# Optimization experiments

Hardware: AMD Instinct MI355X
Metric: run time of the kernel (lower is better)

## Reference

```python
"""One inference step of a 1-layer hybrid streaming encoder (parallel head groups).

Layer: x += W_out [DiffAttn(h) ; ConformerConv(h)],  h = RMSNorm(x)  (one combined input projection W_in)
       x += relu(RMSNorm(x) W_up)^2 W_down;  final RMSNorm.
Frames are grouped in chunks of CHUNK=64; every mixer is chunk-causal.

Inputs:
  x_prompt   (BATCH, SEQ, D_MODEL)            first SEQ frames of BATCH new streams (positions 0..SEQ-1)
  x_sample   (DEC_BATCH, DEC_SEQ, D_MODEL)    next frames of DEC_BATCH running streams (positions PAST_LEN..)
  cache_k    (DEPTH, DEC_BATCH, PAST_LEN, N_HEADS_A, 2*HEAD_DIM_A)   [k1 | k2] rows of the differential attention
  cache_v    (DEPTH, DEC_BATCH, PAST_LEN, N_HEADS_A, V_DIM_A)
  state_conv (DEPTH, DEC_BATCH, CONV_WIDTH-1, WIDTH_B)               last GLU outputs feeding the depthwise conv
  weights (see setup_inputs)
Returns the tuple
  (y_prompt  (BATCH, SEQ, D_MODEL),
   y_sample  (DEC_BATCH, DEC_SEQ, D_MODEL),
   k_prompt  (DEPTH, BATCH, SEQ, N_HEADS_A, 2*HEAD_DIM_A),
   v_prompt  (DEPTH, BATCH, SEQ, N_HEADS_A, V_DIM_A),
   conv_prompt (DEPTH, BATCH, CONV_WIDTH-1, WIDTH_B),
   k_sample  (DEPTH, DEC_BATCH, DEC_SEQ, N_HEADS_A, 2*HEAD_DIM_A),
   v_sample  (DEPTH, DEC_BATCH, DEC_SEQ, N_HEADS_A, V_DIM_A),
   conv_sample (DEPTH, DEC_BATCH, CONV_WIDTH-1, WIDTH_B))
"""
import math
import jax, jax.numpy as jnp
from jax import lax

D_MODEL = 1024
BATCH = 16
SEQ = 2048
DEPTH = 1
DEC_BATCH = 32
DEC_SEQ = 32
PAST_LEN = 2048

CHUNK = 64
Q_BLOCK = 128
N_HEADS_A = D_MODEL // 256
HEAD_DIM_A = 64
V_DIM_A = 2 * HEAD_DIM_A
QK_WIDTH = N_HEADS_A * 2 * HEAD_DIM_A
WIDTH_A = N_HEADS_A * V_DIM_A
WIDTH_B = D_MODEL - WIDTH_A
A_COLS = 2 * QK_WIDTH + WIDTH_A
IN_COLS = A_COLS + 2 * WIDTH_B
CONV_WIDTH = 31
CONV_PAD = CONV_WIDTH - 1
D_FF = 4 * D_MODEL
N_BUCKETS = 32
MAX_DISTANCE = 128
EPS = 1e-6
NEG_INF = -1e30


def _rms_norm(x, g):
    xf = x.astype(jnp.float32)
    y = xf * lax.rsqrt(jnp.mean(xf * xf, axis=-1, keepdims=True) + EPS)
    return (y * g.astype(jnp.float32)).astype(x.dtype)


def _layer_norm(x, g, b):
    xf = x.astype(jnp.float32)
    mu = jnp.mean(xf, axis=-1, keepdims=True)
    var = jnp.mean(jnp.square(xf - mu), axis=-1, keepdims=True)
    y = (xf - mu) * lax.rsqrt(var + EPS)
    return (y * g.astype(jnp.float32) + b.astype(jnp.float32)).astype(x.dtype)


def _rel_bucket(rel):
    half = N_BUCKETS // 2
    max_exact = half // 2
    n = -rel
    ret = jnp.where(n < 0, half, 0)
    n = jnp.abs(n)
    nf = jnp.maximum(n, 1).astype(jnp.float32)
    large = max_exact + (jnp.log(nf / max_exact) / math.log(MAX_DISTANCE / max_exact)
                         * (half - max_exact)).astype(jnp.int32)
    large = jnp.minimum(large, half - 1)
    return ret + jnp.where(n < max_exact, n, large)


def _diff_attention(q, k, v, past_len, rel_bias, lam, subln_g, lam_init):
    B, T = q.shape[0], q.shape[1]
    n_keys = k.shape[1]
    scale = HEAD_DIM_A ** -0.5
    qh = q.reshape(B, T, N_HEADS_A, 2, HEAD_DIM_A) * scale
    kh = k.reshape(B, n_keys, N_HEADS_A, 2, HEAD_DIM_A)
    outs = []
    for start in range(0, T, Q_BLOCK):
        stop = min(start + Q_BLOCK, T)
        k_end = past_len + stop
        q_pos = past_len + jnp.arange(start, stop)
        k_pos = jnp.arange(k_end)
        bias = rel_bias[_rel_bucket(k_pos[None, :] - q_pos[:, None])]
        bias = jnp.transpose(bias, (2, 0, 1)).astype(jnp.float32)
        mask = (k_pos[None, :] // CHUNK) <= (q_pos[:, None] // CHUNK)
        s = jnp.einsum('bqhmd,bkhmd->bhmqk', qh[:, start:stop], kh[:, :k_end]).astype(jnp.float32)
        s = jnp.where(mask, s + bias[None, :, None], NEG_INF)
        p = jax.nn.softmax(s, axis=-1)
        attn = p[:, :, 0] - lam * p[:, :, 1]
        outs.append(jnp.einsum('bhqk,bkhd->bqhd', attn.astype(v.dtype), v[:, :k_end]))
    o = jnp.concatenate(outs, axis=1)
    o = _rms_norm(o, subln_g) * (1.0 - lam_init)
    return o.reshape(B, T, WIDTH_A)


def _causal_depthwise_conv(u_full, w_dw, b_dw):
    y = lax.conv_general_dilated(u_full, w_dw[:, None, :].astype(u_full.dtype), window_strides=(1,),
                                 padding='VALID', dimension_numbers=('NWC', 'WIO', 'NWC'),
                                 feature_group_count=WIDTH_B)
    return y + b_dw


def _layer(x, past_k, past_v, conv_prefix, rel_bias, lam_init, ln1_g, w_in, lq1, lk1, lq2, lk2,
           subln_g, w_dw, b_dw, cln_g, cln_b, w_out, ln2_g, w_up, w_down):
    B, T, _ = x.shape
    h = _rms_norm(x, ln1_g)
    proj = h @ w_in
    q = proj[..., :QK_WIDTH].reshape(B, T, N_HEADS_A, 2 * HEAD_DIM_A)
    k = proj[..., QK_WIDTH:2 * QK_WIDTH].reshape(B, T, N_HEADS_A, 2 * HEAD_DIM_A)
    v = proj[..., 2 * QK_WIDTH:A_COLS].reshape(B, T, N_HEADS_A, V_DIM_A)
    u = proj[..., A_COLS:A_COLS + WIDTH_B] * jax.nn.sigmoid(proj[..., A_COLS + WIDTH_B:])
    if past_k is None:
        past_len, k_all, v_all = 0, k, v
    else:
        past_len = past_k.shape[1]
        k_all = jnp.concatenate([past_k, k], axis=1)
        v_all = jnp.concatenate([past_v, v], axis=1)
    f32 = jnp.float32
    lam = (jnp.exp(jnp.sum(lq1.astype(f32) * lk1.astype(f32)))
           - jnp.exp(jnp.sum(lq2.astype(f32) * lk2.astype(f32))) + lam_init)
    a = _diff_attention(q, k_all, v_all, past_len, rel_bias, lam, subln_g, lam_init)
    u_full = jnp.concatenate([conv_prefix.astype(u.dtype), u], axis=1)
    c = _layer_norm(_causal_depthwise_conv(u_full, w_dw, b_dw), cln_g, cln_b)
    c = c * jax.nn.sigmoid(c)
    x = x + jnp.concatenate([a, c], axis=-1) @ w_out
    h2 = _rms_norm(x, ln2_g)
    x = x + jnp.square(jax.nn.relu(h2 @ w_up)) @ w_down
    return x, k, v, u_full[:, -CONV_PAD:]


def setup_inputs(seed: int = 0) -> dict:
    key = jax.random.key(seed)
    ks = jax.random.split(key, 24)
    n = jax.random.normal
    f = jnp.float32
    H = N_HEADS_A
    return {
        'x_prompt': n(ks[0], (BATCH, SEQ, D_MODEL), f),
        'x_sample': n(ks[1], (DEC_BATCH, DEC_SEQ, D_MODEL), f),
        'cache_k': n(ks[2], (DEPTH, DEC_BATCH, PAST_LEN, H, 2 * HEAD_DIM_A), f),
        'cache_v': n(ks[3], (DEPTH, DEC_BATCH, PAST_LEN, H, V_DIM_A), f),
        'state_conv': 0.5 * n(ks[4], (DEPTH, DEC_BATCH, CONV_PAD, WIDTH_B), f),
        'rel_bias': 0.5 * n(ks[5], (N_BUCKETS, H), f),
        'ln1_g': 1.0 + 0.05 * n(ks[6], (DEPTH, D_MODEL), f),
        'w_in': n(ks[7], (DEPTH, D_MODEL, IN_COLS), f) * D_MODEL ** -0.5,
        'lambda_q1': 0.1 * n(ks[8], (DEPTH, HEAD_DIM_A), f),
        'lambda_k1': 0.1 * n(ks[9], (DEPTH, HEAD_DIM_A), f),
        'lambda_q2': 0.1 * n(ks[10], (DEPTH, HEAD_DIM_A), f),
        'lambda_k2': 0.1 * n(ks[11], (DEPTH, HEAD_DIM_A), f),
        'subln_g': 1.0 + 0.05 * n(ks[12], (DEPTH, V_DIM_A), f),
        'w_dw': n(ks[13], (DEPTH, CONV_WIDTH, WIDTH_B), f) * CONV_WIDTH ** -0.5,
        'b_dw': 0.02 * n(ks[14], (DEPTH, WIDTH_B), f),
        'conv_ln_g': 1.0 + 0.05 * n(ks[15], (DEPTH, WIDTH_B), f),
        'conv_ln_b': 0.02 * n(ks[16], (DEPTH, WIDTH_B), f),
        'w_out': n(ks[17], (DEPTH, WIDTH_A + WIDTH_B, D_MODEL), f) * (WIDTH_A + WIDTH_B) ** -0.5,
        'ln2_g': 1.0 + 0.05 * n(ks[18], (DEPTH, D_MODEL), f),
        'w_up': n(ks[19], (DEPTH, D_MODEL, D_FF), f) * D_MODEL ** -0.5,
        'w_down': n(ks[20], (DEPTH, D_FF, D_MODEL), f) * D_FF ** -0.5,
        'ln_f_g': 1.0 + 0.05 * n(ks[21], (D_MODEL,), f),
    }


def reference(x_prompt, x_sample, cache_k, cache_v, state_conv, rel_bias, ln1_g, w_in,
              lambda_q1, lambda_k1, lambda_q2, lambda_k2, subln_g, w_dw, b_dw, conv_ln_g,
              conv_ln_b, w_out, ln2_g, w_up, w_down, ln_f_g):
    yp, ys = x_prompt, x_sample
    kp, vp, cp, ksm, vsm, csm = [], [], [], [], [], []
    for l in range(DEPTH):
        lam_init = 0.8 - 0.6 * math.exp(-0.3 * l)
        wts = (ln1_g[l], w_in[l], lambda_q1[l], lambda_k1[l], lambda_q2[l], lambda_k2[l],
               subln_g[l], w_dw[l], b_dw[l], conv_ln_g[l], conv_ln_b[l], w_out[l], ln2_g[l],
               w_up[l], w_down[l])
        zero_prefix = jnp.zeros((yp.shape[0], CONV_PAD, WIDTH_B), yp.dtype)
        yp, k1, v1, c1 = _layer(yp, None, None, zero_prefix, rel_bias, lam_init, *wts)
        ys, k2, v2, c2 = _layer(ys, cache_k[l], cache_v[l], state_conv[l], rel_bias, lam_init, *wts)
        kp.append(k1); vp.append(v1); cp.append(c1)
        ksm.append(k2); vsm.append(v2); csm.append(c2)
    yp = _rms_norm(yp, ln_f_g)
    ys = _rms_norm(ys, ln_f_g)
    return (yp, ys, jnp.stack(kp), jnp.stack(vp), jnp.stack(cp), jnp.stack(ksm), jnp.stack(vsm), jnp.stack(csm))
```

## Files before the change

kernel.hip:

```cpp
#include <hip/hip_runtime.h>
#include <hip/hip_bf16.h>
#include <cstdio>
#include <cstdint>
#include <cmath>
namespace pg8 {
#define PG8_LAS __attribute__((address_space(3)))
typedef unsigned short bf16_t;
typedef short bf16x8 __attribute__((ext_vector_type(8)));
typedef float f32x4 __attribute__((ext_vector_type(4)));
typedef unsigned u32x4 __attribute__((ext_vector_type(4)));
constexpr int BM = 256, BK = 64, HALF = 128, HTB = HALF * BK * 2  , STAGE_BYTES = 8 * HTB, NXCD = 8, WGM = 8;

__host__ __device__ __forceinline__ int lds_byte(int r, int c) { const int st = (r >> 4) * 2 + (c >> 5), rr = r & 15, cc = c & 31, ob = rr * 64 + cc * 2; return st * 1024 + (ob ^ (((ob >> 9) & 1) << 5)); }
__host__ __device__ __forceinline__ void stage_rc(int b, int& R, int& C) { const int st = b / 1024, sb = b % 1024, swz = sb ^ (((sb >> 9) & 1) << 5); R = (st >> 1) * 16 + swz / 64; C = (st & 1) * 32 + (swz % 64) / 2; }
__host__ __device__ __forceinline__ int perm32(int rho) { const int n = rho >> 4, i = rho & 15; return 8 * (i >> 2) + 4 * n + (i & 3); }

struct Unit { int pm, pn; };
struct Gemm { const bf16_t* A; const bf16_t* Bt; int M, N, K; };

struct StaticOrder {
    int nM, nN, nwg, G, c;
    __host__ __device__ void init(int M, int N, int G_, int c_) { nM = M / BM; nN = N / BM; nwg = nM * nN; G = G_; c = c_; }
    __host__ __device__ bool next(int i, Unit& u) const {
        const long L = (long)i * G + c; if (L >= nwg) return false;
// ... 19 lines not shown
    __device__ __forceinline__ void operator()(const f32x4 (&acc)[2][2][4][2], const Unit& u, int wr, int wc, int fr, int fq) const {
        const int pn = u.pn; const bool sample = u.pm >= PROMPT_ROWS / BM;
        const int row0 = u.pm * BM + wr * 64 + fr, cl = wc * 32 + 8 * fq;
        if (pn < 2) {
#pragma unroll
            for (int ai = 0; ai < 2; ++ai)
#pragma unroll
                for (int m = 0; m < 4; ++m) { bf16_t* rp = Q + (size_t)(row0 + ai * HALF + m * 16) * 512 + pn * 256 + cl;
#pragma unroll
                    for (int bj = 0; bj < 2; ++bj) *(u32x4*)(rp + bj * HALF) = pack8(acc[ai][bj][m][0] * qscale, acc[ai][bj][m][1] * qscale); }
        } else if (pn < 6) {
            const bool isV = pn >= 4; const int c0 = (pn & 1) * 256 + cl;
#pragma unroll
            for (int ai = 0; ai < 2; ++ai)
#pragma unroll
                for (int m = 0; m < 4; ++m) { const int R = row0 + ai * HALF + m * 16; bf16_t* bp; float* fp;
                    if (!sample) { bp = (isV ? Vp : Kp) + (size_t)R * 512 + c0; fp = (isV ? ovp : okp) + (size_t)R * 512 + c0; }
                    else { const int s = R - PROMPT_ROWS, b = s >> 5, t = s & 31; bp = (isV ? Vc : Kc) + (size_t)(b * KC_ROWS + 2048 + t) * 512 + c0; fp = (isV ? ovs : oks) + (size_t)s * 512 + c0; }
#pragma unroll
                    for (int bj = 0; bj < 2; ++bj) { const f32x4 v0 = acc[ai][bj][m][0], v1 = acc[ai][bj][m][1];
                        *(u32x4*)(bp + bj * HALF) = pack8(v0, v1); *(f32x4*)(fp + bj * HALF) = v0; *(f32x4*)(fp + bj * HALF + 4) = v1; } }
        } else {
            const int c0 = (pn - 6) * 128 + cl;
#pragma unroll
            for (int ai = 0; ai < 2; ++ai)
#pragma unroll
                for (int m = 0; m < 4; ++m) { const int R = row0 + ai * HALF + m * 16; f32x4 o0, o1;
#pragma unroll
                    for (int i = 0; i < 4; ++i) { o0[i] = acc[ai][0][m][0][i] * sigmoidf_fast(acc[ai][1][m][0][i]); o1[i] = acc[ai][0][m][1][i] * sigmoidf_fast(acc[ai][1][m][1][i]); }
                    *(u32x4*)(U + (size_t)R * 512 + c0) = pack8(o0, o1); }
        }
    }
};
struct EpiResF32 {
    static constexpr bool PERM = false, AFTER_DRAIN = false;
    const float* resP; const float* resS; float* out;
    __device__ __forceinline__ void operator()(const f32x4 (&acc)[2][2][4][2], const Unit& u, int wr, int wc, int fr, int fq) const {
        const int row0 = u.pm * BM + wr * 64 + fr, col0 = u.pn * BM + wc * 32 + 4 * fq;
        const float* rbase = (u.pm >= PROMPT_ROWS / BM) ? resS - (size_t)PROMPT_ROWS * 1024 : resP;
#pragma unroll
        for (int ai = 0; ai < 2; ++ai)
#pragma unroll
            for (int m = 0; m < 4; ++m) { const size_t off = (size_t)(row0 + ai * HALF + m * 16) * 1024 + col0;
#pragma unroll
                for (int bj = 0; bj < 2; ++bj)
#pragma unroll
                    for (int n = 0; n < 2; ++n) { const f32x4 r = *(const f32x4*)(rbase + off + bj * HALF + n * 16); *(f32x4*)(out + off + bj * HALF + n * 16) = r + acc[ai][bj][m][n]; } }
    }
};
struct EpiRelu2 {
    static constexpr bool PERM = true, AFTER_DRAIN = false;
    bf16_t* O; int ldc;
    __device__ __forceinline__ void operator()(const f32x4 (&acc)[2][2][4][2], const Unit& u, int wr, int wc, int fr, int fq) const {
        const int row0 = u.pm * BM + wr * 64 + fr, col0 = u.pn * BM + wc * 32 + 8 * fq;
#pragma unroll
        for (int ai = 0; ai < 2; ++ai)
#pragma unroll
            for (int m = 0; m < 4; ++m) { bf16_t* rp = O + (size_t)(row0 + ai * HALF + m * 16) * ldc + col0;
#pragma unroll
                for (int bj = 0; bj < 2; ++bj) { f32x4 v0 = acc[ai][bj][m][0], v1 = acc[ai][bj][m][1];
#pragma unroll
                    for (int i = 0; i < 4; ++i) { const float a = fmaxf(v0[i], 0.f), b = fmaxf(v1[i], 0.f); v0[i] = a * a; v1[i] = b * b; }
                    *(u32x4*)(rp + bj * HALF) = pack8(v0, v1); } }
    }
};

template <class Epi, class Sched, bool ALIGN_EPI = false, bool SP2 = false>
__device__ __forceinline__ void gemm_phase(PG8_LAS unsigned char* lds, const Gemm g, const Sched& S, const Epi& E) {
    const int tid = threadIdx.x, wid = __builtin_amdgcn_readfirstlane(tid >> 6), lane = tid & 63, wr = wid >> 2, wc = wid & 3, fr = lane & 15, fq = lane >> 4;
    const int K = g.K, nt = K / BK;
    unsigned voffA[2], voffB[2];
#pragma unroll
    for (int i = 0; i < 2; ++i) { int R, C; stage_rc(tid * 16 + i * 8192, R, C); const int Rb = Epi::PERM ? ((R & ~31) + perm32(R & 31)) : R;
        voffA[i] = (unsigned)(R * K + C) * 2u; voffB[i] = (unsigned)(Rb * K + C) * 2u; }
    const size_t kstep = (size_t)(BK * 2);
    const size_t hstep = (size_t)HALF * K * 2;
    const size_t tstep = 2 * hstep;
    const unsigned ldsw = (unsigned)wid * 1024u;
    const int aoff = lds_byte(wr * 64 + fr, fq * 8), boff = lds_byte(wc * 32 + fr, fq * 8);
#define PG8_SA(b, h) (((b) * 2 + (h)) * HTB)
#define PG8_SB(b, h) ((4 + (b) * 2 + (h)) * HTB)
#define PG8_STAGE(bufoff, gbase, voff) do { _Pragma("unroll") for (int _i = 0; _i < 2; ++_i) \
        __builtin_amdgcn_global_load_lds((const unsigned*)((const char*)(gbase) + (voff)[_i]), (PG8_LAS unsigned*)(lds + (bufoff) + ldsw + _i * 8192), 16, 0, 0); } while (0)
#define PG8_LDA(dst, b, h) do { _Pragma("unroll") for (int m = 0; m < 4; ++m) _Pragma("unroll") for (int k = 0; k < 2; ++k) dst[m][k] = *(const PG8_LAS bf16x8*)(lds + PG8_SA(b, h) + aoff + m * 2048 + k * 1024); } while (0)
#define PG8_LDB(dst, b, h) do { _Pragma("unroll") for (int n = 0; n < 2; ++n) _Pragma("unroll") for (int k = 0; k < 2; ++k) dst[n][k] = *(const PG8_LAS bf16x8*)(lds + PG8_SB(b, h) + boff + n * 2048 + k * 1024); } while (0)
#define PG8_MMA(ai, bj, At, Bt) do { __builtin_amdgcn_s_setprio(1); _Pragma("unroll") for (int m = 0; m < 4; ++m) _Pragma("unroll") for (int n = 0; n < 2; ++n) _Pragma("unroll") for (int k = 0; k < 2; ++k) \
        acc[ai][bj][m][n] = __builtin_amdgcn_mfma_f32_16x16x32_bf16(Bt[n][k], At[m][k], acc[ai][bj][m][n], 0, 0, 0); __builtin_amdgcn_s_setprio(0); } while (0)
#define PG8_WAIT_V(n) asm volatile("s_waitcnt vmcnt(" #n ")" ::: "memory")
#define PG8_WAIT_L(n) asm volatile("s_waitcnt lgkmcnt(" #n ")" ::: "memory")
#define PG8_BAR __builtin_amdgcn_s_barrier()
#define PG8_SCHED __builtin_amdgcn_sched_barrier(0)
    Unit cur, nxt; int ui = 0;
    if (!S.next(0, cur)) return;
    f32x4 acc[2][2][4][2];
#pragma unroll
    for (int a = 0; a < 2; ++a)
// ... 68 lines not shown
#pragma unroll
                    for (int n = 0; n < 2; ++n) acc[a][b][m][n] = (f32x4){0.f, 0.f, 0.f, 0.f};
        cur = nxt; cA = nA; cB = nB; ++ui;
        if constexpr (ALIGN_EPI) { if (wr == 1) PG8_BAR; }
    }
    PG8_WAIT_V(0);
    if constexpr (!ALIGN_EPI) { if (wr == 0) PG8_BAR; }
    PG8_BAR;
    if constexpr (Epi::AFTER_DRAIN) { E.fused(acc, cur, wr, wc, fr, fq, lds, wid, lane); S.done(cur); }
#undef PG8_SA
#undef PG8_SB
#undef PG8_STAGE
#undef PG8_LDA
#undef PG8_LDB
#undef PG8_MMA
#undef PG8_WAIT_V
#undef PG8_WAIT_L
#undef PG8_BAR
#undef PG8_SCHED
}
}

constexpr int DM = 1024, NSEQ_P = 16, TP = 2048, NSEQ_S = 32, TS = 32, PAST = 2048;
constexpr int MROWS = NSEQ_P * TP + NSEQ_S * TS;
constexpr int NH = 4, INCOLS = 2560, DFF = 4096, CW = 31, CPAD = 30, WB = 512;
constexpr float EPS = 1e-6f, LAM_INIT = 0.2f;
constexpr float LOG2E = 1.4426950408889634f;
constexpr size_t O_YP = 0, O_YS = (size_t)NSEQ_P * TP * DM, O_KP = O_YS + (size_t)NSEQ_S * TS * DM, O_VP = O_KP + (size_t)NSEQ_P * TP * 512,
                 O_CP = O_VP + (size_t)NSEQ_P * TP * 512, O_KS = O_CP + (size_t)NSEQ_P * CPAD * WB, O_VS = O_KS + (size_t)NSEQ_S * TS * 512,
                 O_CS = O_VS + (size_t)NSEQ_S * TS * 512, O_END = O_CS + (size_t)NSEQ_S * CPAD * WB;
static_assert(O_END == 69943296, "output size");
constexpr size_t MiB = 1u << 20;
constexpr size_t WS_CTL = 0, CTL_ZERO_BYTES = 1 * MiB;
constexpr size_t WS_WIN = 2 * MiB, WS_WOUT = 7 * MiB, WS_WUP = 9 * MiB, WS_WDN = 17 * MiB;
constexpr size_t WS_XN = 26 * MiB;
constexpr size_t WS_H = 92 * MiB;
constexpr size_t WS_Q = 92 * MiB, WS_KP = 125 * MiB, WS_VP = 157 * MiB, WS_KC = 189 * MiB, WS_VC = 255 * MiB, WS_U = 321 * MiB, WS_AC = 354 * MiB, WS_END = 420 * MiB;
static_assert(WS_XN + (size_t)MROWS * DM * 2 <= WS_H && WS_H + (size_t)MROWS * DFF * 2 <= WS_END && WS_KC + (size_t)NSEQ_S * pg8::KC_ROWS * 512 * 2 <= WS_VC && WS_VC + (size_t)NSEQ_S * pg8::KC_ROWS * 512 * 2 <= WS_U && WS_U + (size_t)MROWS * 512 * 2 <= WS_AC && WS_AC + (size_t)MROWS * DM * 2 <= WS_END, "ws map");
constexpr int CW_TMO = 0, CW_CODE = 1, CW_BAR = 4096;

constexpr int RING_OFF = 0, RING_BYTES = 131072;
constexpr int LDSCTL_OFF = RING_BYTES, MISC_OFF = LDSCTL_OFF + 320;
constexpr int LDS_BYTES = 147456;
constexpr int NWAVES = 8;

#define GAS __attribute__((address_space(1)))
#define LAS __attribute__((address_space(3)))
typedef unsigned short bf16;
typedef unsigned v4u __attribute__((ext_vector_type(4)));
typedef float f32x4 __attribute__((ext_vector_type(4)));
typedef float f32x16 __attribute__((ext_vector_type(16)));
typedef short bf16x8 __attribute__((ext_vector_type(8)));
typedef short s16x4 __attribute__((ext_vector_type(4)));
typedef GAS unsigned gu32;
#define RLX_AGENT __ATOMIC_RELAXED, __HIP_MEMORY_SCOPE_AGENT
#define LDS_WAIT() asm volatile("s_waitcnt lgkmcnt(0)" ::: "memory")
#define VM_WAIT() asm volatile("s_waitcnt vmcnt(0)" ::: "memory")
__device__ __forceinline__ unsigned f2bf(float f) { unsigned u = __builtin_bit_cast(unsigned, f); return (u + 0x7fffu + ((u >> 16) & 1u)) >> 16; }
__device__ __forceinline__ unsigned pk2(float lo, float hi) { return f2bf(lo) | (f2bf(hi) << 16); }
__device__ __forceinline__ float bf2f(unsigned short h) { return __builtin_bit_cast(float, (unsigned)h << 16); }

namespace att {
constexpr int SLOTK = 16384, SLOTV = 16384;
constexpr int L_K = 0, L_V = 2 * SLOTK, L_WS = L_V + 2 * SLOTV, L_TAB = L_WS + 2048, L_END = L_TAB + 4 * 192 * 4;
static_assert(L_END <= RING_BYTES, "attention LDS");
__device__ __forceinline__ int crow(int r, int hi) { return (r & 3) + 8 * (r >> 2) + 4 * hi; }
typedef float f32x2_t __attribute__((ext_vector_type(2))); typedef __bf16 bf16x2_t __attribute__((ext_vector_type(2)));
__device__ __forceinline__ unsigned cvtpk_s(float lo, float hi) { f32x2_t v = {lo, hi}; bf16x2_t b = __builtin_convertvector(v, bf16x2_t); return __builtin_bit_cast(unsigned, b); }
typedef short v4i16_t __attribute__((ext_vector_type(4)));
__device__ __forceinline__ s16x4 vtr(const LAS unsigned char* p) { return __builtin_bit_cast(s16x4, __builtin_amdgcn_ds_read_tr16_b64_v4i16((LAS v4i16_t*)p)); }
__device__ __forceinline__ void glds(const bf16* g, LAS unsigned char* l) { __builtin_amdgcn_global_load_lds((const unsigned*)g, (LAS unsigned*)l, 16, 0, 0); }
// ... 157 lines not shown
        unsigned* bar = b.bar;
        __builtin_amdgcn_s_waitcnt(0);
        unsigned nloc = b.st[0], nx = b.st[1];
        if (nloc == 0u) { xcd_barrier_complete(bar, b.x, nloc, nx); b.st[0] = nloc; b.st[1] = nx; }
        const unsigned old = xb_add(&bar[XB_XSUB(b.x)], 1u);
        const unsigned gen = old / nloc;
        if (old + 1u == (gen + 1u) * nloc) {
            __builtin_amdgcn_fence(__ATOMIC_RELEASE, "agent");
            asm volatile("s_waitcnt vmcnt(0)" ::: "memory");
            const unsigned og = xb_add(&bar[XB_TOP], 1u);
            const unsigned tg = og / nx;
            if (og + 1u == (tg + 1u) * nx) xb_add(&bar[XB_TOPGEN], 1u);
            else XB_SPIN(xb_ld(&bar[XB_TOPGEN]) == tg, bar);
            __builtin_amdgcn_fence(__ATOMIC_ACQUIRE, "agent");
            xb_add(&bar[XB_XGEN(b.x)], 1u);
            asm volatile("s_waitcnt vmcnt(0)" ::: "memory");
        } else {
            XB_SPIN(xb_ld(&bar[XB_XGEN(b.x)]) == gen, bar);
            __builtin_amdgcn_fence(__ATOMIC_ACQUIRE, "agent");
            asm volatile("s_waitcnt vmcnt(0)" ::: "memory");
        }
    }
    __syncthreads();
}

struct Frame {
    LAS unsigned char* lds;
    volatile LAS unsigned* MISC;
    gu32* ctl;
    int tid, lane, wave;
    int vcu, G;
    const float *xp, *xs, *cache_k, *cache_v, *state_conv, *rel_bias, *ln1_g, *w_in, *lq1, *lk1, *lq2, *lk2, *subln_g, *w_dw, *b_dw, *cln_g, *cln_b, *w_out, *ln2_g, *w_up, *w_down, *lnf_g;
    float* out;
    bf16 *Win_t, *Wout_t, *Wup_t, *Wdn_t, *XN, *Q, *Kp, *Vp, *Kc, *Vc, *U, *AC, *H;
};
__device__ __forceinline__ float wave_sum(float v) {
#pragma unroll
    for (int o = 1; o < 64; o <<= 1) v += __shfl_xor(v, o);
    return v;
}
__device__ __forceinline__ void p0_transpose_item(const float* W, int K, int N, bf16* WT, LAS float* scr, int k0, int n0, int sn0, int lane) {
#pragma unroll 8
    for (int i = 0; i < 32; ++i) { const int kk = 2 * i + (lane >> 5); scr[kk * 33 + (lane & 31)] = W[(size_t)(k0 + kk) * N + sn0 + (lane & 31)]; }
    LDS_WAIT(); asm volatile("" ::: "memory");
    const int c = lane & 7;
#pragma unroll
    for (int j = 0; j < 4; ++j) { const int n = (lane >> 3) + 8 * j; const LAS float* s = scr + (8 * c) * 33 + n;
        v4u o; o.x = pk2(s[0 * 33], s[1 * 33]); o.y = pk2(s[2 * 33], s[3 * 33]); o.z = pk2(s[4 * 33], s[5 * 33]); o.w = pk2(s[6 * 33], s[7 * 33]);
        *(GAS v4u*)(WT + (size_t)(n0 + n) * K + k0 + 8 * c) = o; }
    LDS_WAIT(); asm volatile("" ::: "memory");
}
__device__ __forceinline__ int win_src_col(int n0) {
    if (n0 < 1536) return n0;
    const int j = n0 - 1536, t = j >> 8, jj = j & 255;
    return jj < 128 ? 1536 + 128 * t + jj : 2048 + 128 * t + (jj - 128);
}
template <bool BF> __device__ __forceinline__ void rms_row(const float* xrow, const float* g, void* orow, int lane) {
    const GAS f32x4* xr = (const GAS f32x4*)xrow + lane; const GAS f32x4* gr = (const GAS f32x4*)g + lane;
    f32x4 v[4]; float s = 0.f;
#pragma unroll
    for (int j = 0; j < 4; ++j) { v[j] = xr[64 * j]; s += (v[j].x * v[j].x + v[j].y * v[j].y) + (v[j].z * v[j].z + v[j].w * v[j].w); }
    const float rstd = 1.0f / sqrtf(wave_sum(s) * (1.0f / 1024.0f) + EPS);
#pragma unroll
    for (int j = 0; j < 4; ++j) { const f32x4 gg = gr[64 * j]; const f32x4 y = v[j] * rstd * gg;
        if (BF) ((GAS unsigned long long*)orow)[lane + 64 * j] = (unsigned long long)pk2(y.x, y.y) | ((unsigned long long)pk2(y.z, y.w) << 32);
        else ((GAS f32x4*)orow)[lane + 64 * j] = y; }
}
__device__ __forceinline__ const float* x_row(const Frame& F, int R) { return R < pg8::PROMPT_ROWS ? F.xp + (size_t)R * DM : F.xs + (size_t)(R - pg8::PROMPT_ROWS) * DM; }

__device__ __forceinline__ void p0_prologue(Frame& F) {
    LAS float* scr = (LAS float*)(F.lds + RING_OFF + F.wave * 16384);
    const int gw = F.vcu * NWAVES + F.wave, NGW = F.G * NWAVES;
    constexpr int I_IN = (DM / 64) * (INCOLS / 32), I_OUT = (DM / 64) * (DM / 32), I_UP = (DM / 64) * (DFF / 32), I_DN = (DFF / 64) * (DM / 32);
    constexpr int NITEMS = I_IN + I_OUT + I_UP + I_DN;
    for (int it = gw; it < NITEMS; it += NGW) {
        int r = it;
        if (r < I_IN) { const int nb = INCOLS / 32, kb = r / nb, n0 = 32 * (r % nb); p0_transpose_item(F.w_in, DM, INCOLS, F.Win_t, scr, 64 * kb, n0, win_src_col(n0), F.lane); continue; } r -= I_IN;
        if (r < I_OUT) { const int nb = DM / 32, kb = r / nb, n0 = 32 * (r % nb); p0_transpose_item(F.w_out, DM, DM, F.Wout_t, scr, 64 * kb, n0, n0, F.lane); continue; } r -= I_OUT;
        if (r < I_UP) { const int nb = DFF / 32, kb = r / nb, n0 = 32 * (r % nb); p0_transpose_item(F.w_up, DM, DFF, F.Wup_t, scr, 64 * kb, n0, n0, F.lane); continue; } r -= I_UP;
        { const int nb = DM / 32, kb = r / nb, n0 = 32 * (r % nb); p0_transpose_item(F.w_down, DFF, DM, F.Wdn_t, scr, 64 * kb, n0, n0, F.lane); }
    }
    for (int R = gw; R < MROWS; R += NGW) rms_row<true>(x_row(F, R), F.ln1_g, F.XN + (size_t)R * DM, F.lane);
    const int gt = (F.vcu * NWAVES + F.wave) * 64 + F.lane, NGT = NGW * 64;
    constexpr int GPB = PAST * 512 / 8;
    for (int g = gt; g < NSEQ_S * GPB; g += NGT) { const int b = g / GPB, w = g % GPB; const size_t so = (size_t)g * 8, dof = ((size_t)b * pg8::KC_ROWS * 512) + (size_t)w * 8;
        const f32x4 a0 = *(const GAS f32x4*)(F.cache_k + so), a1 = *(const GAS f32x4*)(F.cache_k + so + 4), b0 = *(const GAS f32x4*)(F.cache_v + so), b1 = *(const GAS f32x4*)(F.cache_v + so + 4);
        v4u ko, vo; ko.x = pk2(a0.x, a0.y); ko.y = pk2(a0.z, a0.w); ko.z = pk2(a1.x, a1.y); ko.w = pk2(a1.z, a1.w); vo.x = pk2(b0.x, b0.y); vo.y = pk2(b0.z, b0.w); vo.z = pk2(b1.x, b1.y); vo.w = pk2(b1.z, b1.w);
        *(GAS v4u*)(F.Kc + dof) = ko; *(GAS v4u*)(F.Vc + dof) = vo; }
    constexpr int ZPB = 32 * 512 / 8;
    for (int g = gt; g < NSEQ_S * ZPB; g += NGT) { const int b = g / ZPB, w = g % ZPB; const size_t dof = ((size_t)b * pg8::KC_ROWS + 2080) * 512 + (size_t)w * 8; const v4u z = {0u, 0u, 0u, 0u};
        *(GAS v4u*)(F.Kc + dof) = z; *(GAS v4u*)(F.Vc + dof) = z; }
}

__device__ __forceinline__ void attn_phase(Frame& F) {
    LAS float* tab = (LAS float*)(F.lds + att::L_TAB);
    for (int i = F.tid; i < 4 * 192; i += NWAVES * 64) { const int h = i / 192, d = i % 192 - 128; tab[i] = F.rel_bias[att::t5_bucket(d) * NH + h] * LOG2E; }
    float s1 = 0.f, s2 = 0.f;
    for (int i = 0; i < 64; ++i) { s1 += F.lq1[i] * F.lk1[i]; s2 += F.lq2[i] * F.lk2[i]; }
    const float lam = expf(s1) - expf(s2) + LAM_INIT;
    __syncthreads();
    for (int pg = F.vcu; pg < 256; pg += F.G) {
        const int bh = pg >> 2, s = pg & 3, b = bh >> 2, h = bh & 3;
        for (int i = 0; i < 4; ++i) { const int qb = (i == 0) ? 15 - s : (i == 1) ? 8 + s : (i == 2) ? 7 - s : s;
            att::AUnit u; u.Q = F.Q + (size_t)(b * TP + 128 * qb) * 512; u.K = F.Kp + (size_t)b * TP * 512; u.V = F.Vp + (size_t)b * TP * 512; u.O = F.AC + (size_t)(b * TP + 128 * qb) * 1024;
            u.h = h; u.NT = 2 * qb + 2; u.nkeys = 64 * u.NT; u.qpos0 = 128 * qb; u.nrb = 4;
            att::attn_unit(u, F.lds, lam, F.subln_g); }
    }
    for (int su = F.vcu; su < NSEQ_S * NH; su += F.G) {
        const int b = su >> 2, h = su & 3;
        att::AUnit u; u.Q = F.Q + (size_t)(pg8::PROMPT_ROWS + b * TS) * 512; u.K = F.Kc + (size_t)b * pg8::KC_ROWS * 512; u.V = F.Vc + (size_t)b * pg8::KC_ROWS * 512; u.O = F.AC + (size_t)(pg8::PROMPT_ROWS + b * TS) * 1024;
        u.h = h; u.NT = 33; u.nkeys = PAST + TS; u.qpos0 = PAST; u.nrb = 1;
        att::attn_unit(u, F.lds, lam, F.subln_g);
// ... 54 lines not shown
#pragma unroll
            for (int ww = 0; ww < 4; ++ww) { a += red[(4 * h + ww) * 16 + 2 * i]; q += red[(4 * h + ww) * 16 + 2 * i + 1]; }
            const float mean = a * (1.0f / WB), var = fmaxf(q * (1.0f / WB) - mean * mean, 0.f);
            stat[2 * r] = mean; stat[2 * r + 1] = 1.0f / sqrtf(var + EPS); }
        __syncthreads();
#pragma unroll
        for (int i = 0; i < 8; ++i) { const float mean = stat[2 * (8 * rh + i)], rstd = stat[2 * (8 * rh + i) + 1];
            float v0 = (y0[i] - mean) * rstd * lg.x + lb.x, v1 = (y1[i] - mean) * rstd * lg.y + lb.y; v0 = v0 * pg8::sigmoidf_fast(v0); v1 = v1 * pg8::sigmoidf_fast(v1);
            *(unsigned*)(F.AC + (size_t)(rowbase + tb + i) * 1024 + 512 + c) = pk2(v0, v1);
            const int t = tb + i; if (t >= T - CPAD) *(float2*)(ost + (size_t)(t - (T - CPAD)) * WB + c) = make_float2(u0[CPAD + i], u1[CPAD + i]); }
        __syncthreads();
    }
}

#ifndef MK_N_LAUNCHES
#define MK_N_LAUNCHES 1
#endif
constexpr int N_PHASES = 8;
constexpr int N_LAUNCHES = MK_N_LAUNCHES;
struct Args { const float* in[22]; float* out; unsigned char* ws; int ph_lo, ph_hi, li, pad; };
__global__ void __launch_bounds__(NWAVES * 64, 2) fwd_kernel(Args args) {
    extern __shared__ __attribute__((aligned(16))) unsigned char lds[];
    Frame F;
    F.lds = (LAS unsigned char*)lds;
    F.MISC = (volatile LAS unsigned*)(F.lds + MISC_OFF);
    F.tid = threadIdx.x; F.lane = F.tid & 63; F.wave = __builtin_amdgcn_readfirstlane(F.tid >> 6);
    F.G = gridDim.x; { const int bx = blockIdx.x; F.vcu = (F.G % 8 == 0) ? (bx % 8) * (F.G / 8) + bx / 8 : bx; }
    unsigned char* ws = args.ws;
    F.ctl = (gu32*)(ws + WS_CTL);
    F.xp = args.in[0]; F.xs = args.in[1]; F.cache_k = args.in[2]; F.cache_v = args.in[3]; F.state_conv = args.in[4]; F.rel_bias = args.in[5]; F.ln1_g = args.in[6]; F.w_in = args.in[7];
    F.lq1 = args.in[8]; F.lk1 = args.in[9]; F.lq2 = args.in[10]; F.lk2 = args.in[11]; F.subln_g = args.in[12]; F.w_dw = args.in[13]; F.b_dw = args.in[14]; F.cln_g = args.in[15]; F.cln_b = args.in[16];
    F.w_out = args.in[17]; F.ln2_g = args.in[18]; F.w_up = args.in[19]; F.w_down = args.in[20]; F.lnf_g = args.in[21]; F.out = args.out;
    F.Win_t = (bf16*)(ws + WS_WIN); F.Wout_t = (bf16*)(ws + WS_WOUT); F.Wup_t = (bf16*)(ws + WS_WUP); F.Wdn_t = (bf16*)(ws + WS_WDN); F.XN = (bf16*)(ws + WS_XN);
    F.Q = (bf16*)(ws + WS_Q); F.Kp = (bf16*)(ws + WS_KP); F.Vp = (bf16*)(ws + WS_VP); F.Kc = (bf16*)(ws + WS_KC); F.Vc = (bf16*)(ws + WS_VC); F.U = (bf16*)(ws + WS_U); F.AC = (bf16*)(ws + WS_AC); F.H = (bf16*)(ws + WS_H);
    for (int u = F.tid; u < (LDS_BYTES - LDSCTL_OFF) / 4; u += NWAVES * 64) ((LAS unsigned*)(F.lds + LDSCTL_OFF))[u] = 0u;
    __syncthreads();
    XcdBarrier bar; bar.bar = (unsigned*)(F.ctl + CW_BAR); bar.x = 0; bar.st = nullptr;
    if (N_LAUNCHES == 1) bar = xcd_barrier_post((unsigned*)(F.ctl + CW_BAR), F.MISC + 8);
    const int lo = args.ph_lo, hi = args.ph_hi;
#define IN(k) (lo <= (k) && (k) < hi)
#define SEAM(k) do { if (IN(k) && IN((k) + 1)) xcd_barrier(bar); } while (0)
#ifndef REP_PHASE
#define REP_PHASE -1
#endif
#ifndef REP_N
#define REP_N 1
#endif
#define NREP(k) (((k) == REP_PHASE) ? 1 + REP_N : 1)
    const float QSCALE = 0.125f * LOG2E;

    if (IN(0)) for (int rep = 0; rep < NREP(0); ++rep) { p0_prologue(F); SEAM(0); }
    if (IN(1)) for (int rep = 0; rep < NREP(1); ++rep) {
        pg8::Gemm g{F.XN, F.Win_t, MROWS, INCOLS, DM}; pg8::StaticOrder S; S.init(MROWS, INCOLS, F.G, (int)blockIdx.x);
        pg8::EpiProj E{F.Q, F.Kp, F.Vp, F.Kc, F.Vc, F.U, F.out + O_KP, F.out + O_VP, F.out + O_KS, F.out + O_VS, QSCALE};
        pg8::gemm_phase<pg8::EpiProj, pg8::StaticOrder, true, true>(F.lds + RING_OFF, g, S, E);
        SEAM(1);
    }
    if (IN(2)) { for (int rep = 0; rep < NREP(2); ++rep) attn_phase(F); for (int rep = 0; rep < NREP(8); ++rep) conv_phase(F); SEAM(2); }
    if (IN(3)) for (int rep = 0; rep < NREP(3); ++rep) {
        pg8::Gemm g{F.AC, F.Wout_t, MROWS, DM, DM}; pg8::StaticOrder S; S.init(MROWS, DM, F.G, (int)blockIdx.x);
        pg8::EpiResF32 E{F.xp, F.xs, F.out};
        pg8::gemm_phase<pg8::EpiResF32, pg8::StaticOrder, true, true>(F.lds + RING_OFF, g, S, E);
        SEAM(3);
    }
    if (IN(4)) for (int rep = 0; rep < NREP(4); ++rep) {
        const int gw = F.vcu * NWAVES + F.wave, NGW = F.G * NWAVES;
        for (int R = gw; R < MROWS; R += NGW) rms_row<true>(F.out + (size_t)R * DM, F.ln2_g, F.XN + (size_t)R * DM, F.lane);
        SEAM(4);
    }
    if (IN(5)) for (int rep = 0; rep < NREP(5); ++rep) {
        pg8::Gemm g{F.XN, F.Wup_t, MROWS, DFF, DM}; pg8::StaticOrder S; S.init(MROWS, DFF, F.G, (int)blockIdx.x);
        pg8::EpiRelu2 E{F.H, DFF};
        pg8::gemm_phase<pg8::EpiRelu2, pg8::StaticOrder, true, true>(F.lds + RING_OFF, g, S, E);
        SEAM(5);
    }
    if (IN(6)) {
        pg8::Gemm g{F.H, F.Wdn_t, MROWS, DM, DFF}; pg8::StaticOrder S; S.init(MROWS, DM, F.G, (int)blockIdx.x);
        pg8::EpiResF32 E{F.out, F.out + (size_t)pg8::PROMPT_ROWS * DM, F.out};
        pg8::gemm_phase<pg8::EpiResF32, pg8::StaticOrder, true, true>(F.lds + RING_OFF, g, S, E);
        SEAM(6);
    }
    if (IN(7)) {
        const int gw = F.vcu * NWAVES + F.wave, NGW = F.G * NWAVES;
        for (int R = gw; R < MROWS; R += NGW) rms_row<false>(F.out + (size_t)R * DM, F.lnf_g, F.out + (size_t)R * DM, F.lane);
    }
#undef IN
#undef SEAM
}

extern "C" void kernel_launch(void* const* d_in, const int* in_sizes, int n_in, void* d_out, int out_size, void* d_ws, size_t ws_size, hipStream_t stream) {
    static int grid = 0;
    if (grid == 0) {
        if (n_in != 22 || (size_t)out_size != O_END || ws_size < WS_END) { fprintf(stderr, "kernel_launch: unexpected shapes: n_in %d out %d ws %zu; nothing launched\n", n_in, out_size, ws_size); grid = -1; return; }
        int dev = 0, cus = 0, per_cu = 0;
        if (hipGetDevice(&dev) != hipSuccess || hipDeviceGetAttribute(&cus, hipDeviceAttributeMultiprocessorCount, dev) != hipSuccess) { fprintf(stderr, "kernel_launch: device query failed\n"); grid = -1; return; }
        if (hipFuncSetAttribute((const void*)fwd_kernel, hipFuncAttributeMaxDynamicSharedMemorySize, LDS_BYTES) != hipSuccess) { fprintf(stderr, "kernel_launch: hipFuncSetAttribute failed\n"); grid = -1; return; }
        if (hipOccupancyMaxActiveBlocksPerMultiprocessor(&per_cu, (const void*)fwd_kernel, NWAVES * 64, LDS_BYTES) != hipSuccess || per_cu < 1) { fprintf(stderr, "kernel_launch: occupancy query reports %d blocks per CU\n", per_cu); }
        (void)hipGetLastError();
        grid = cus;
    }
    if (grid < 0) return;
    (void)hipMemsetAsync((char*)d_ws + WS_CTL, 0, CTL_ZERO_BYTES, stream);
    Args a{};
    for (int i = 0; i < 22; ++i) a.in[i] = (const float*)d_in[i];
    a.out = (float*)d_out; a.ws = (unsigned char*)d_ws;
    for (int li = 0; li < N_LAUNCHES; ++li) {
        a.ph_lo = (N_LAUNCHES == 1) ? 0 : li; a.ph_hi = (N_LAUNCHES == 1) ? N_PHASES : li + 1; a.li = li;
        hipLaunchKernelGGL(fwd_kernel, dim3(grid), dim3(NWAVES * 64), LDS_BYTES, stream, a);
    }
}
```

Measured before the change: 1.466 ms.

## Fold second RMSNorm into W_out epilogue and W_up gain/row-scale

Removes the standalone RMSNorm pass between the output projection and the FFN up-projection. The W_out epilogue now adds the residual, writes the un-normalised row in bf16 to XN, and stores per-row partial sums of squares. The ln2 gain is folded into the transposed W_up weights, and the per-row rsqrt scale is applied in the relu² epilogue. The down-projection reads the residual back from the bf16 copy instead of the fp32 output. This drops one grid barrier and a full read/write of the activations. In exchange, the residual stream is now held in bf16 between the two sublayers, which reduces precision, and the fp32 residual store after W_out is gone.

```diff
diff --git a/kernel.hip b/kernel.hip
--- a/kernel.hip
+++ b/kernel.hip
@@ -75,36 +75,58 @@
         }
     }
 };
-struct EpiResF32 {
-    static constexpr bool PERM = false, AFTER_DRAIN = false;
-    const float* resP; const float* resS; float* out;
+struct EpiRes1 {
+    static constexpr bool PERM = true, AFTER_DRAIN = false;
+    const float* resP; const float* resS; bf16_t* XB; float* ssq;
     __device__ __forceinline__ void operator()(const f32x4 (&acc)[2][2][4][2], const Unit& u, int wr, int wc, int fr, int fq) const {
-        const int row0 = u.pm * BM + wr * 64 + fr, col0 = u.pn * BM + wc * 32 + 4 * fq;
+        const int row0 = u.pm * BM + wr * 64 + fr, col0 = u.pn * BM + wc * 32 + 8 * fq;
         const float* rbase = (u.pm >= PROMPT_ROWS / BM) ? resS - (size_t)PROMPT_ROWS * 1024 : resP;
 #pragma unroll
         for (int ai = 0; ai < 2; ++ai)
 #pragma unroll
-            for (int m = 0; m < 4; ++m) { const size_t off = (size_t)(row0 + ai * HALF + m * 16) * 1024 + col0;
-#pragma unroll
-                for (int bj = 0; bj < 2; ++bj)
-#pragma unroll
-                    for (int n = 0; n < 2; ++n) { const f32x4 r = *(const f32x4*)(rbase + off + bj * HALF + n * 16); *(f32x4*)(out + off + bj * HALF + n * 16) = r + acc[ai][bj][m][n]; } }
+            for (int m = 0; m < 4; ++m) { const int R = row0 + ai * HALF + m * 16; const size_t off = (size_t)R * 1024 + col0; float q = 0.f;
+#pragma unroll
+                for (int bj = 0; bj < 2; ++bj) { const f32x4 r0 = *(const f32x4*)(rbase + off + bj * HALF), r1 = *(const f32x4*)(rbase + off + bj * HALF + 4);
+                    const f32x4 v0 = r0 + acc[ai][bj][m][0], v1 = r1 + acc[ai][bj][m][1];
+                    q += (v0[0] * v0[0] + v0[1] * v0[1]) + (v0[2] * v0[2] + v0[3] * v0[3]) + (v1[0] * v1[0] + v1[1] * v1[1]) + (v1[2] * v1[2] + v1[3] * v1[3]);
+                    *(u32x4*)(XB + off + bj * HALF) = pack8(v0, v1); }
+                q += __shfl_xor(q, 16); q += __shfl_xor(q, 32);
+                if (fq == 0) ssq[(size_t)R * 16 + u.pn * 4 + wc] = q; }
     }
 };
 struct EpiRelu2 {
     static constexpr bool PERM = true, AFTER_DRAIN = false;
-    bf16_t* O; int ldc;
+    bf16_t* O; int ldc; const float* ssq; float eps;
     __device__ __forceinline__ void operator()(const f32x4 (&acc)[2][2][4][2], const Unit& u, int wr, int wc, int fr, int fq) const {
         const int row0 = u.pm * BM + wr * 64 + fr, col0 = u.pn * BM + wc * 32 + 8 * fq;
 #pragma unroll
         for (int ai = 0; ai < 2; ++ai)
 #pragma unroll
-            for (int m = 0; m < 4; ++m) { bf16_t* rp = O + (size_t)(row0 + ai * HALF + m * 16) * ldc + col0;
+            for (int m = 0; m < 4; ++m) { const int R = row0 + ai * HALF + m * 16; const f32x4* sp = (const f32x4*)(ssq + (size_t)R * 16);
+                const f32x4 s0 = sp[0], s1 = sp[1], s2 = sp[2], s3 = sp[3]; const f32x4 st = (s0 + s1) + (s2 + s3);
+                const float rstd = 1.0f / sqrtf(((st[0] + st[1]) + (st[2] + st[3])) * (1.0f / 1024.0f) + eps);
+                bf16_t* rp = O + (size_t)R * ldc + col0;
 #pragma unroll
                 for (int bj = 0; bj < 2; ++bj) { f32x4 v0 = acc[ai][bj][m][0], v1 = acc[ai][bj][m][1];
 #pragma unroll
-                    for (int i = 0; i < 4; ++i) { const float a = fmaxf(v0[i], 0.f), b = fmaxf(v1[i], 0.f); v0[i] = a * a; v1[i] = b * b; }
+                    for (int i = 0; i < 4; ++i) { const float a = fmaxf(v0[i], 0.f) * rstd, b = fmaxf(v1[i], 0.f) * rstd; v0[i] = a * a; v1[i] = b * b; }
                     *(u32x4*)(rp + bj * HALF) = pack8(v0, v1); } }
+    }
+};
+struct EpiRes2 {
+    static constexpr bool PERM = true, AFTER_DRAIN = false;
+    const bf16_t* XB; float* out;
+    __device__ __forceinline__ void operator()(const f32x4 (&acc)[2][2][4][2], const Unit& u, int wr, int wc, int fr, int fq) const {
+        const int row0 = u.pm * BM + wr * 64 + fr, col0 = u.pn * BM + wc * 32 + 8 * fq;
+#pragma unroll
+        for (int ai = 0; ai < 2; ++ai)
+#pragma unroll
+            for (int m = 0; m < 4; ++m) { const size_t off = (size_t)(row0 + ai * HALF + m * 16) * 1024 + col0;
+#pragma unroll
+                for (int bj = 0; bj < 2; ++bj) { const u32x4 w = *(const u32x4*)(XB + off + bj * HALF); f32x4 r0, r1;
+                    r0[0] = __builtin_bit_cast(float, w.x << 16); r0[1] = __builtin_bit_cast(float, w.x & 0xffff0000u); r0[2] = __builtin_bit_cast(float, w.y << 16); r0[3] = __builtin_bit_cast(float, w.y & 0xffff0000u);
+                    r1[0] = __builtin_bit_cast(float, w.z << 16); r1[1] = __builtin_bit_cast(float, w.z & 0xffff0000u); r1[2] = __builtin_bit_cast(float, w.w << 16); r1[3] = __builtin_bit_cast(float, w.w & 0xffff0000u);
+                    *(f32x4*)(out + off + bj * HALF) = r0 + acc[ai][bj][m][0]; *(f32x4*)(out + off + bj * HALF + 4) = r1 + acc[ai][bj][m][1]; } }
     }
 };
 
@@ -239,11 +261,12 @@
 static_assert(O_END == 69943296, "output size");
 constexpr size_t MiB = 1u << 20;
 constexpr size_t WS_CTL = 0, CTL_ZERO_BYTES = 1 * MiB;
-constexpr size_t WS_WIN = 2 * MiB, WS_WOUT = 7 * MiB, WS_WUP = 9 * MiB, WS_WDN = 17 * MiB;
-constexpr size_t WS_XN = 26 * MiB;
-constexpr size_t WS_H = 92 * MiB;
-constexpr size_t WS_Q = 92 * MiB, WS_KP = 125 * MiB, WS_VP = 157 * MiB, WS_KC = 189 * MiB, WS_VC = 255 * MiB, WS_U = 321 * MiB, WS_AC = 354 * MiB, WS_END = 420 * MiB;
-static_assert(WS_XN + (size_t)MROWS * DM * 2 <= WS_H && WS_H + (size_t)MROWS * DFF * 2 <= WS_END && WS_KC + (size_t)NSEQ_S * pg8::KC_ROWS * 512 * 2 <= WS_VC && WS_VC + (size_t)NSEQ_S * pg8::KC_ROWS * 512 * 2 <= WS_U && WS_U + (size_t)MROWS * 512 * 2 <= WS_AC && WS_AC + (size_t)MROWS * DM * 2 <= WS_END, "ws map");
+constexpr size_t WS_SSQ = 1 * MiB + 512 * 1024;
+constexpr size_t WS_WIN = 4 * MiB, WS_WOUT = 9 * MiB, WS_WUP = 11 * MiB, WS_WDN = 19 * MiB;
+constexpr size_t WS_XN = 27 * MiB;
+constexpr size_t WS_H = 93 * MiB;
+constexpr size_t WS_Q = 93 * MiB, WS_KP = 126 * MiB, WS_VP = 158 * MiB, WS_KC = 190 * MiB, WS_VC = 256 * MiB, WS_U = 322 * MiB, WS_AC = 355 * MiB, WS_END = 421 * MiB;
+static_assert(WS_SSQ + (size_t)MROWS * 16 * 4 <= WS_WIN && WS_WDN + (size_t)DM * DFF * 2 <= WS_XN && WS_XN + (size_t)MROWS * DM * 2 <= WS_H && WS_H + (size_t)MROWS * DFF * 2 <= WS_END && WS_KC + (size_t)NSEQ_S * pg8::KC_ROWS * 512 * 2 <= WS_VC && WS_VC + (size_t)NSEQ_S * pg8::KC_ROWS * 512 * 2 <= WS_U && WS_U + (size_t)MROWS * 512 * 2 <= WS_AC && WS_AC + (size_t)MROWS * DM * 2 <= WS_END, "ws map");
 constexpr int CW_TMO = 0, CW_CODE = 1, CW_BAR = 4096;
 
 constexpr int RING_OFF = 0, RING_BYTES = 131072;
@@ -467,16 +490,16 @@
     int vcu, G;
     const float *xp, *xs, *cache_k, *cache_v, *state_conv, *rel_bias, *ln1_g, *w_in, *lq1, *lk1, *lq2, *lk2, *subln_g, *w_dw, *b_dw, *cln_g, *cln_b, *w_out, *ln2_g, *w_up, *w_down, *lnf_g;
     float* out;
-    bf16 *Win_t, *Wout_t, *Wup_t, *Wdn_t, *XN, *Q, *Kp, *Vp, *Kc, *Vc, *U, *AC, *H;
+    bf16 *Win_t, *Wout_t, *Wup_t, *Wdn_t, *XN, *Q, *Kp, *Vp, *Kc, *Vc, *U, *AC, *H; float* ssq;
 };
 __device__ __forceinline__ float wave_sum(float v) {
 #pragma unroll
     for (int o = 1; o < 64; o <<= 1) v += __shfl_xor(v, o);
     return v;
 }
-__device__ __forceinline__ void p0_transpose_item(const float* W, int K, int N, bf16* WT, LAS float* scr, int k0, int n0, int sn0, int lane) {
+__device__ __forceinline__ void p0_transpose_item(const float* W, int K, int N, bf16* WT, LAS float* scr, int k0, int n0, int sn0, int lane, const float* kgain = nullptr) {
 #pragma unroll 8
-    for (int i = 0; i < 32; ++i) { const int kk = 2 * i + (lane >> 5); scr[kk * 33 + (lane & 31)] = W[(size_t)(k0 + kk) * N + sn0 + (lane & 31)]; }
+    for (int i = 0; i < 32; ++i) { const int kk = 2 * i + (lane >> 5); const float gk = kgain ? kgain[k0 + kk] : 1.0f; scr[kk * 33 + (lane & 31)] = W[(size_t)(k0 + kk) * N + sn0 + (lane & 31)] * gk; }
     LDS_WAIT(); asm volatile("" ::: "memory");
     const int c = lane & 7;
 #pragma unroll
@@ -512,7 +535,7 @@
         int r = it;
         if (r < I_IN) { const int nb = INCOLS / 32, kb = r / nb, n0 = 32 * (r % nb); p0_transpose_item(F.w_in, DM, INCOLS, F.Win_t, scr, 64 * kb, n0, win_src_col(n0), F.lane); continue; } r -= I_IN;
         if (r < I_OUT) { const int nb = DM / 32, kb = r / nb, n0 = 32 * (r % nb); p0_transpose_item(F.w_out, DM, DM, F.Wout_t, scr, 64 * kb, n0, n0, F.lane); continue; } r -= I_OUT;
-        if (r < I_UP) { const int nb = DFF / 32, kb = r / nb, n0 = 32 * (r % nb); p0_transpose_item(F.w_up, DM, DFF, F.Wup_t, scr, 64 * kb, n0, n0, F.lane); continue; } r -= I_UP;
+        if (r < I_UP) { const int nb = DFF / 32, kb = r / nb, n0 = 32 * (r % nb); p0_transpose_item(F.w_up, DM, DFF, F.Wup_t, scr, 64 * kb, n0, n0, F.lane, F.ln2_g); continue; } r -= I_UP;
         { const int nb = DM / 32, kb = r / nb, n0 = 32 * (r % nb); p0_transpose_item(F.w_down, DFF, DM, F.Wdn_t, scr, 64 * kb, n0, n0, F.lane); }
     }
     for (int R = gw; R < MROWS; R += NGW) rms_row<true>(x_row(F, R), F.ln1_g, F.XN + (size_t)R * DM, F.lane);
@@ -633,7 +656,7 @@
     F.lq1 = args.in[8]; F.lk1 = args.in[9]; F.lq2 = args.in[10]; F.lk2 = args.in[11]; F.subln_g = args.in[12]; F.w_dw = args.in[13]; F.b_dw = args.in[14]; F.cln_g = args.in[15]; F.cln_b = args.in[16];
     F.w_out = args.in[17]; F.ln2_g = args.in[18]; F.w_up = args.in[19]; F.w_down = args.in[20]; F.lnf_g = args.in[21]; F.out = args.out;
     F.Win_t = (bf16*)(ws + WS_WIN); F.Wout_t = (bf16*)(ws + WS_WOUT); F.Wup_t = (bf16*)(ws + WS_WUP); F.Wdn_t = (bf16*)(ws + WS_WDN); F.XN = (bf16*)(ws + WS_XN);
-    F.Q = (bf16*)(ws + WS_Q); F.Kp = (bf16*)(ws + WS_KP); F.Vp = (bf16*)(ws + WS_VP); F.Kc = (bf16*)(ws + WS_KC); F.Vc = (bf16*)(ws + WS_VC); F.U = (bf16*)(ws + WS_U); F.AC = (bf16*)(ws + WS_AC); F.H = (bf16*)(ws + WS_H);
+    F.Q = (bf16*)(ws + WS_Q); F.Kp = (bf16*)(ws + WS_KP); F.Vp = (bf16*)(ws + WS_VP); F.Kc = (bf16*)(ws + WS_KC); F.Vc = (bf16*)(ws + WS_VC); F.U = (bf16*)(ws + WS_U); F.AC = (bf16*)(ws + WS_AC); F.H = (bf16*)(ws + WS_H); F.ssq = (float*)(ws + WS_SSQ);
     for (int u = F.tid; u < (LDS_BYTES - LDSCTL_OFF) / 4; u += NWAVES * 64) ((LAS unsigned*)(F.lds + LDSCTL_OFF))[u] = 0u;
     __syncthreads();
     XcdBarrier bar; bar.bar = (unsigned*)(F.ctl + CW_BAR); bar.x = 0; bar.st = nullptr;
@@ -660,25 +683,20 @@
     if (IN(2)) { for (int rep = 0; rep < NREP(2); ++rep) attn_phase(F); for (int rep = 0; rep < NREP(8); ++rep) conv_phase(F); SEAM(2); }
     if (IN(3)) for (int rep = 0; rep < NREP(3); ++rep) {
         pg8::Gemm g{F.AC, F.Wout_t, MROWS, DM, DM}; pg8::StaticOrder S; S.init(MROWS, DM, F.G, (int)blockIdx.x);
-        pg8::EpiResF32 E{F.xp, F.xs, F.out};
-        pg8::gemm_phase<pg8::EpiResF32, pg8::StaticOrder, true, true>(F.lds + RING_OFF, g, S, E);
+        pg8::EpiRes1 E{F.xp, F.xs, F.XN, F.ssq};
+        pg8::gemm_phase<pg8::EpiRes1, pg8::StaticOrder, true, true>(F.lds + RING_OFF, g, S, E);
         SEAM(3);
-    }
-    if (IN(4)) for (int rep = 0; rep < NREP(4); ++rep) {
-        const int gw = F.vcu * NWAVES + F.wave, NGW = F.G * NWAVES;
-        for (int R = gw; R < MROWS; R += NGW) rms_row<true>(F.out + (size_t)R * DM, F.ln2_g, F.XN + (size_t)R * DM, F.lane);
-        SEAM(4);
     }
     if (IN(5)) for (int rep = 0; rep < NREP(5); ++rep) {
         pg8::Gemm g{F.XN, F.Wup_t, MROWS, DFF, DM}; pg8::StaticOrder S; S.init(MROWS, DFF, F.G, (int)blockIdx.x);
-        pg8::EpiRelu2 E{F.H, DFF};
+        pg8::EpiRelu2 E{F.H, DFF, F.ssq, EPS};
         pg8::gemm_phase<pg8::EpiRelu2, pg8::StaticOrder, true, true>(F.lds + RING_OFF, g, S, E);
         SEAM(5);
     }
     if (IN(6)) {
         pg8::Gemm g{F.H, F.Wdn_t, MROWS, DM, DFF}; pg8::StaticOrder S; S.init(MROWS, DM, F.G, (int)blockIdx.x);
-        pg8::EpiResF32 E{F.out, F.out + (size_t)pg8::PROMPT_ROWS * DM, F.out};
-        pg8::gemm_phase<pg8::EpiResF32, pg8::StaticOrder, true, true>(F.lds + RING_OFF, g, S, E);
+        pg8::EpiRes2 E{F.XN, F.out};
+        pg8::gemm_phase<pg8::EpiRes2, pg8::StaticOrder, true, true>(F.lds + RING_OFF, g, S, E);
         SEAM(6);
     }
     if (IN(7)) {
```

New measurement: 1.388 ms. 1.06x faster.
